# Optimization experiments

Measured on AMD Instinct MI355X. Metric: run time of the kernel, lower is better.

The kernel has to match this reference:

```python
import jax, jax.numpy as jnp
from jax import lax
import numpy as np

D_MODEL = 2048
BATCH = 1
SEQ = 16384
DEPTH = 2

D_FF = 5632
NORM_EPS = 1e-6
NEG = -1e30

A_HEADS = 4
A_DQK = 128
A_DV = 256
A_WIDTH = A_HEADS * A_DV
A_CHUNK = 64

B_HEADS = 8
B_Q_LORA = 384
B_KV_LORA = 256
B_NOPE = 128
B_ROPE = 64
B_DV = 128
B_QBLOCK = 128
ROPE_BASE = 10000.0

C_WIDTH = 1024
C_BLOCKS = 8
C_BLOCK_DIM = C_WIDTH // C_BLOCKS
C_CONV = 4
C_POW = 8.0

N_BRANCH = 3
BR_WIDTH = 1024

IN_SPLITS = (A_HEADS * A_DQK, A_HEADS * A_DQK, A_WIDTH, A_HEADS, A_HEADS, A_WIDTH,
             B_Q_LORA, B_KV_LORA, B_ROPE,
             C_WIDTH,
             N_BRANCH * D_MODEL)
N_IN = sum(IN_SPLITS)


def rmsnorm(x, g):
    xf = x.astype(jnp.float32)
    y = xf * lax.rsqrt(jnp.mean(xf * xf, axis=-1, keepdims=True) + NORM_EPS)
    return (y * g.astype(jnp.float32)).astype(x.dtype)


def swiglu(x, w_gate, w_up, w_down):
    return (jax.nn.silu(x @ w_gate) * (x @ w_up)) @ w_down


def apply_rope(x, cos, sin):
    xf = x.astype(jnp.float32)
    x1, x2 = jnp.split(xf, 2, axis=-1)
    return jnp.concatenate([x1 * cos - x2 * sin, x1 * sin + x2 * cos], axis=-1).astype(x.dtype)


def _to_chunks(t):
    b, s, h = t.shape[:3]
    t = t.reshape((b, s // A_CHUNK, A_CHUNK, h) + t.shape[3:])
    perm = (1, 0, 3, 2) + tuple(range(4, t.ndim))
    return t.transpose(perm)


def mlstm_chunkwise(q, k, v, i_pre, f_pre):
    b, s, h, _ = q.shape
    qf = q.astype(jnp.float32) * (A_DQK ** -0.5)
    kf = k.astype(jnp.float32)
    vf = v.astype(jnp.float32)
    log_i = i_pre.astype(jnp.float32)
    log_f = jax.nn.log_sigmoid(f_pre.astype(jnp.float32))
    xs = (_to_chunks(qf), _to_chunks(kf), _to_chunks(vf), _to_chunks(log_i), _to_chunks(log_f))
    causal = jnp.tril(jnp.ones((A_CHUNK, A_CHUNK), dtype=bool))

    def step(carry, inp):
        c_prev, n_prev, m_prev = carry
        qc, kc, vc, ic, lfc = inp
        bcum = jnp.cumsum(lfc, axis=-1)
        b_tot = bcum[..., -1]
        d_intra = bcum[..., :, None] - bcum[..., None, :] + ic[..., None, :]
        d_intra = jnp.where(causal, d_intra, NEG)
        d_inter = bcum + m_prev[..., None]
        m_t = jnp.maximum(jnp.max(d_intra, axis=-1), d_inter)
        w_intra = jnp.exp(d_intra - m_t[..., None])
        w_inter = jnp.exp(d_inter - m_t)
        sc = jnp.einsum('bhtd,bhsd->bhts', qc, kc) * w_intra
        num = (jnp.einsum('bhts,bhsv->bhtv', sc, vc)
               + w_inter[..., None] * jnp.einsum('bhtd,bhdv->bhtv', qc, c_prev))
        den = jnp.sum(sc, axis=-1) + w_inter * jnp.einsum('bhtd,bhd->bht', qc, n_prev)
        h_out = num / jnp.maximum(jnp.abs(den), jnp.exp(-m_t))[..., None]
        d_state = b_tot[..., None] - bcum + ic
        m_new = jnp.maximum(b_tot + m_prev, jnp.max(d_state, axis=-1))
        w_state = jnp.exp(d_state - m_new[..., None])
        w_prev = jnp.exp(b_tot + m_prev - m_new)
        c_new = w_prev[..., None, None] * c_prev + jnp.einsum('bhs,bhsd,bhsv->bhdv', w_state, kc, vc)
        n_new = w_prev[..., None] * n_prev + jnp.einsum('bhs,bhsd->bhd', w_state, kc)
        return (c_new, n_new, m_new), h_out

    init = (jnp.zeros((b, h, A_DQK, A_DV), jnp.float32),
            jnp.zeros((b, h, A_DQK), jnp.float32),
            jnp.full((b, h), NEG, jnp.float32))
    _, hs = lax.scan(step, init, xs)
    return hs.transpose(1, 0, 3, 2, 4).reshape(b, s, h, A_DV)


def mla_attention(q, k, v):
    b, s, h, dk = q.shape
    nb = s // B_QBLOCK
    scale = (B_NOPE + B_ROPE) ** -0.5
    qb = q.reshape(b, nb, B_QBLOCK, h, dk).transpose(1, 0, 2, 3, 4)
    kpos = jnp.arange(s)

    def block(args):
        qblk, start = args
        sc = jnp.einsum('bqhd,bkhd->bhqk', qblk, k).astype(jnp.float32) * scale
        qpos = start + jnp.arange(B_QBLOCK)
        sc = jnp.where(kpos[None, :] <= qpos[:, None], sc, NEG)
        p = jax.nn.softmax(sc, axis=-1)
        return jnp.einsum('bhqk,bkhd->bqhd', p.astype(v.dtype), v)

    out = lax.map(block, (qb, jnp.arange(nb) * B_QBLOCK))
    return out.transpose(1, 0, 2, 3, 4).reshape(b, s, h * B_DV)


def causal_depthwise_conv(x, w, bias):
    y = lax.conv_general_dilated(x, w[:, None, :].astype(x.dtype), window_strides=(1,),
                                 padding=[(C_CONV - 1, 0)],
                                 dimension_numbers=('NWC', 'WIO', 'NWC'),
                                 feature_group_count=x.shape[-1])
    return y + bias


def rg_lru(x, w_a, b_a, w_x, b_x, lam):
    b, s, c = x.shape
    xb = x.reshape(b, s, C_BLOCKS, C_BLOCK_DIM)
    r = jax.nn.sigmoid(jnp.einsum('bsnd,nde->bsne', xb, w_a).reshape(b, s, c) + b_a).astype(jnp.float32)
    gi = jax.nn.sigmoid(jnp.einsum('bsnd,nde->bsne', xb, w_x).reshape(b, s, c) + b_x).astype(jnp.float32)
    log_a = -C_POW * r * jax.nn.softplus(-lam.astype(jnp.float32))
    a = jnp.exp(log_a)
    u = jnp.sqrt(-jnp.expm1(2.0 * log_a)) * (gi * x.astype(jnp.float32))

    def combine(left, right):
        a1, b1 = left
        a2, b2 = right
        return a1 * a2, a2 * b1 + b2

    _, h = lax.associative_scan(combine, (a, u), axis=1)
    return h.astype(x.dtype)


def hybrid_layer(x, cos, sin, ffn1_norm, ffn1_w_gate, ffn1_w_up, ffn1_w_down, mix_norm, w_in,
                 mlstm_gate_bias, mlstm_out_norm, mla_q_norm, mla_w_uq, mla_kv_norm, mla_w_ukv,
                 lru_conv_w, lru_conv_b, lru_w_a, lru_b_a, lru_w_x, lru_b_x, lru_lambda,
                 w_branch, w_out, ffn2_norm, ffn2_w_gate, ffn2_w_up, ffn2_w_down):
    b, s, _ = x.shape
    x = x + 0.5 * swiglu(rmsnorm(x, ffn1_norm), ffn1_w_gate, ffn1_w_up, ffn1_w_down)

    u = rmsnorm(x, mix_norm)
    proj = u @ w_in
    offsets = np.cumsum(IN_SPLITS)[:-1].tolist()
    (a_q, a_k, a_v, a_i, a_f, a_o, b_cq, b_ckv, b_kr, c_x, gates) = jnp.split(proj, offsets, axis=-1)

    h_a = mlstm_chunkwise(a_q.reshape(b, s, A_HEADS, A_DQK), a_k.reshape(b, s, A_HEADS, A_DQK),
                          a_v.reshape(b, s, A_HEADS, A_DV),
                          a_i + mlstm_gate_bias[:A_HEADS], a_f + mlstm_gate_bias[A_HEADS:])
    h_a = rmsnorm(h_a, mlstm_out_norm.reshape(A_HEADS, A_DV)).reshape(b, s, A_WIDTH)
    y_a = (jax.nn.sigmoid(a_o.astype(jnp.float32)) * h_a).astype(x.dtype)

    q = (rmsnorm(b_cq, mla_q_norm) @ mla_w_uq).reshape(b, s, B_HEADS, B_NOPE + B_ROPE)
    q_nope, q_rope = jnp.split(q, [B_NOPE], axis=-1)
    q_rope = apply_rope(q_rope, cos[None, :, None, :], sin[None, :, None, :])
    kv = (rmsnorm(b_ckv, mla_kv_norm) @ mla_w_ukv).reshape(b, s, B_HEADS, B_NOPE + B_DV)
    k_nope, v_b = jnp.split(kv, [B_NOPE], axis=-1)
    k_rope = apply_rope(b_kr, cos[None], sin[None])
    k_b = jnp.concatenate([k_nope, jnp.broadcast_to(k_rope[:, :, None, :], (b, s, B_HEADS, B_ROPE))], axis=-1)
    q_b = jnp.concatenate([q_nope, q_rope], axis=-1)
    y_b = mla_attention(q_b, k_b, v_b)

    xc = causal_depthwise_conv(c_x, lru_conv_w, lru_conv_b)
    y_c = rg_lru(xc, lru_w_a, lru_b_a, lru_w_x, lru_b_x, lru_lambda)

    branches = jnp.stack([y_a, y_b, y_c], axis=2)
    proj_b = jnp.einsum('bsjc,jcd->bsjd', branches, w_branch)
    g = jax.nn.sigmoid(gates.reshape(b, s, N_BRANCH, D_MODEL))
    z = jnp.sum(g * proj_b, axis=2)
    x = x + z @ w_out

    x = x + 0.5 * swiglu(rmsnorm(x, ffn2_norm), ffn2_w_gate, ffn2_w_up, ffn2_w_down)
    return x


def setup_inputs(seed: int = 0) -> dict:
    key = jax.random.key(seed)
    ks = jax.random.split(key, 32)
    f32 = jnp.float32
    L = DEPTH

    def nrm(k, shape, fan_in):
        return jax.random.normal(k, shape, f32) * (fan_in ** -0.5)

    def gain(k, shape):
        return 1.0 + 0.01 * jax.random.normal(k, shape, f32)

    f_bias = jnp.linspace(3.0, 6.0, A_HEADS, dtype=f32)[None, :] + 0.01 * jax.random.normal(ks[7], (L, A_HEADS), f32)
    i_bias = 0.1 * jax.random.normal(ks[8], (L, A_HEADS), f32)
    a8 = jax.random.uniform(ks[20], (L, C_WIDTH), f32, 0.9, 0.999)
    a_base = a8 ** (1.0 / C_POW)
    lam = jnp.log(a_base) - jnp.log1p(-a_base)
    return {
        "x": jax.random.normal(ks[0], (BATCH, SEQ, D_MODEL), f32),
        "ffn1_norm": gain(ks[1], (L, D_MODEL)),
        "ffn1_w_gate": nrm(ks[2], (L, D_MODEL, D_FF), D_MODEL),
        "ffn1_w_up": nrm(ks[3], (L, D_MODEL, D_FF), D_MODEL),
        "ffn1_w_down": nrm(ks[4], (L, D_FF, D_MODEL), D_FF),
        "mix_norm": gain(ks[5], (L, D_MODEL)),
        "w_in": nrm(ks[6], (L, D_MODEL, N_IN), D_MODEL),
        "mlstm_gate_bias": jnp.concatenate([i_bias, f_bias], axis=-1),
        "mlstm_out_norm": gain(ks[9], (L, A_WIDTH)),
        "mla_q_norm": gain(ks[10], (L, B_Q_LORA)),
        "mla_w_uq": nrm(ks[11], (L, B_Q_LORA, B_HEADS * (B_NOPE + B_ROPE)), B_Q_LORA),
        "mla_kv_norm": gain(ks[12], (L, B_KV_LORA)),
        "mla_w_ukv": nrm(ks[13], (L, B_KV_LORA, B_HEADS * (B_NOPE + B_DV)), B_KV_LORA),
        "lru_conv_w": nrm(ks[14], (L, C_CONV, C_WIDTH), C_CONV),
        "lru_conv_b": 0.01 * jax.random.normal(ks[15], (L, C_WIDTH), f32),
        "lru_w_a": nrm(ks[16], (L, C_BLOCKS, C_BLOCK_DIM, C_BLOCK_DIM), C_BLOCK_DIM),
        "lru_b_a": 0.01 * jax.random.normal(ks[17], (L, C_WIDTH), f32),
        "lru_w_x": nrm(ks[18], (L, C_BLOCKS, C_BLOCK_DIM, C_BLOCK_DIM), C_BLOCK_DIM),
        "lru_b_x": 0.01 * jax.random.normal(ks[19], (L, C_WIDTH), f32),
        "lru_lambda": lam,
        "w_branch": nrm(ks[21], (L, N_BRANCH, BR_WIDTH, D_MODEL), BR_WIDTH),
        "w_out": nrm(ks[22], (L, D_MODEL, D_MODEL), D_MODEL),
        "ffn2_norm": gain(ks[23], (L, D_MODEL)),
        "ffn2_w_gate": nrm(ks[24], (L, D_MODEL, D_FF), D_MODEL),
        "ffn2_w_up": nrm(ks[25], (L, D_MODEL, D_FF), D_MODEL),
        "ffn2_w_down": nrm(ks[26], (L, D_FF, D_MODEL), D_FF),
        "final_norm": gain(ks[27], (D_MODEL,)),
    }


def reference(x, ffn1_norm, ffn1_w_gate, ffn1_w_up, ffn1_w_down, mix_norm, w_in,
              mlstm_gate_bias, mlstm_out_norm, mla_q_norm, mla_w_uq, mla_kv_norm, mla_w_ukv,
              lru_conv_w, lru_conv_b, lru_w_a, lru_b_a, lru_w_x, lru_b_x, lru_lambda,
              w_branch, w_out, ffn2_norm, ffn2_w_gate, ffn2_w_up, ffn2_w_down, final_norm):
    s = x.shape[1]
    pos = jnp.arange(s, dtype=jnp.float32)
    inv_freq = jnp.power(ROPE_BASE, -jnp.arange(0, B_ROPE, 2, dtype=jnp.float32) / B_ROPE)
    ang = pos[:, None] * inv_freq[None, :]
    cos, sin = jnp.cos(ang), jnp.sin(ang)
    for l in range(DEPTH):
        x = hybrid_layer(x, cos, sin, ffn1_norm[l], ffn1_w_gate[l], ffn1_w_up[l], ffn1_w_down[l],
                         mix_norm[l], w_in[l], mlstm_gate_bias[l], mlstm_out_norm[l],
                         mla_q_norm[l], mla_w_uq[l], mla_kv_norm[l], mla_w_ukv[l],
                         lru_conv_w[l], lru_conv_b[l], lru_w_a[l], lru_b_a[l], lru_w_x[l], lru_b_x[l],
# ... rest of the reference not shown
```

## Files before the change

kernel.hip:

```cpp
#include <hip/hip_runtime.h>
#include <hip/hip_cooperative_groups.h>
#include <cstdio>
#include <cstdint>
namespace cg = cooperative_groups;

#define DI __device__ __forceinline__
#define LAS __attribute__((address_space(3)))
typedef unsigned short bf16_t;
typedef short bf16x8 __attribute__((ext_vector_type(8)));
typedef short s16x4 __attribute__((ext_vector_type(4)));
typedef float f32x2 __attribute__((ext_vector_type(2)));
typedef float f32x4 __attribute__((ext_vector_type(4)));
typedef float f32x16 __attribute__((ext_vector_type(16)));
typedef unsigned u32x2 __attribute__((ext_vector_type(2)));
typedef unsigned u32x4 __attribute__((ext_vector_type(4)));
typedef __bf16 bf16x2_t __attribute__((ext_vector_type(2)));

constexpr int S = 16384, DM = 2048, FF = 5632, NIN = 10952, NP = 11008;
constexpr float EPS = 1e-6f;
constexpr int PC_Q = 0, PC_K = 512, PC_V = 1024, PC_O = 2048, PC_CQ = 3072, PC_CKV = 3456, PC_KR = 3712, PC_CX = 3776, PC_G = 4800, PC_I = 10944, PC_F = 10948;
constexpr float MQS = 0.08838834764831845f;
constexpr float AQS = 0.07216878364870322f * 1.4426950408889634f;

constexpr size_t MiB = 1u << 20;
constexpr size_t WS_TAB = 0;
constexpr size_t WS_SMALL = 4 * MiB;
constexpr size_t WS_WFFGU = 12 * MiB;
constexpr size_t WS_WFFD = 56 * MiB;
constexpr size_t WS_WIN = 78 * MiB;
constexpr size_t WS_WUQ = 121 * MiB;
constexpr size_t WS_WUKV = 123 * MiB;
constexpr size_t WS_WLRU = 124 * MiB;
constexpr size_t WS_WBR = 125 * MiB;
constexpr size_t WS_WOUT = 137 * MiB;
constexpr size_t WS_XN = 145 * MiB;
constexpr size_t WS_P = 209 * MiB;
constexpr size_t WS_Q = 553 * MiB;
constexpr size_t WS_KN = 601 * MiB;
constexpr size_t WS_VT = 633 * MiB;
constexpr size_t WS_Y = 665 * MiB;
constexpr size_t WS_XC = 761 * MiB;
constexpr size_t WS_CS = 793 * MiB;
constexpr size_t WS_END = 857 * MiB;
constexpr int SM_BT = 0, SM_MC = 1024, SM_MPREV = 2048, SM_DN = 4096  , SM_CA = 4096 + 131072  , SM_CH = SM_CA + 262144, SM_CARRY = SM_CH + 262144, SM_SP = SM_CARRY + 262144;

__device__ const float INVF[32] = {1.0f, 0.7498942613601685f, 0.5623413324356079f, 0.4216965138912201f, 0.3162277638912201f, 0.23713737726211548f, 0.17782793939113617f, 0.133352130651474f, 0.10000000149011612f, 0.07498941570520401f, 0.05623413249850273f, 0.04216965287923813f, 0.03162277489900589f, 0.023713737726211548f, 0.017782794311642647f, 0.01333521492779255f, 0.009999999776482582f, 0.007498941849917173f, 0.005623413249850273f, 0.0042169648222625256f, 0.003162277629598975f, 0.00237137358635664f, 0.0017782794311642647f, 0.0013335214462131262f, 0.0010000000474974513f, 0.0007498942431993783f, 0.000562341301701963f, 0.0004216965171508491f, 0.0003162277571391314f, 0.00023713737027719617f, 0.00017782794020604342f, 0.0001333521504420787f};

DI int opaque_tid() { int t = threadIdx.x; asm volatile("" : "+v"(t)); return t; }
DI float bf2f(bf16_t v) { return __uint_as_float((unsigned)v << 16); }
DI float bflo(unsigned w) { return __uint_as_float(w << 16); }
DI float bfhi(unsigned w) { return __uint_as_float(w & 0xffff0000u); }
DI unsigned pk2(float lo, float hi) { f32x2 v = {lo, hi}; bf16x2_t b = __builtin_convertvector(v, bf16x2_t); return __builtin_bit_cast(unsigned, b); }
DI bf16_t f2bf(float f) { return (bf16_t)(pk2(f, 0.f) & 0xffffu); }
DI float wave_sum(float v) {
#pragma unroll
    for (int o = 1; o < 64; o <<= 1) v += __shfl_xor(v, o);
    return v;
}
DI float wave_max(float v) {
#pragma unroll
    for (int o = 1; o < 64; o <<= 1) v = fmaxf(v, __shfl_xor(v, o));
    return v;
}
DI float wave_incl_scan(float v, int lane) {
#pragma unroll
    for (int o = 1; o < 64; o <<= 1) { const float n = __shfl_up(v, o); if (lane >= o) v += n; }
    return v;
}
DI float sigmoidf_(float x) { return 1.f / (1.f + __expf(-x)); }
DI float logsigmoid_(float x) { return fminf(x, 0.f) - log1pf(expf(-fabsf(x))); }
DI f32x16 mfma32(bf16x8 a, bf16x8 b, f32x16 c) { return __builtin_amdgcn_mfma_f32_32x32x16_bf16(a, b, c, 0, 0, 0); }
DI int crow(int r, int h) { return (r & 3) + 8 * (r >> 2) + 4 * h; }
DI int pi32(int m) { return (m & ~12) | ((m & 4) << 1) | ((m & 8) >> 1); }
typedef short v4i16_t __attribute__((ext_vector_type(4)));
DI s16x4 tr16(LAS const unsigned char* p) { return __builtin_bit_cast(s16x4, __builtin_amdgcn_ds_read_tr16_b64_v4i16((LAS v4i16_t*)p)); }
DI bf16x8 tr_frag(LAS const unsigned char* p, int rs) {
    const s16x4 lo = tr16(p), hi = tr16(p + 4 * rs);
    return __builtin_shufflevector(lo, hi, 0, 1, 2, 3, 4, 5, 6, 7);
}
DI bf16x8 pack8(float a0, float a1, float a2, float a3, float a4, float a5, float a6, float a7) {
    u32x4 w; w.x = pk2(a0, a1); w.y = pk2(a2, a3); w.z = pk2(a4, a5); w.w = pk2(a6, a7); return __builtin_bit_cast(bf16x8, w);
}

namespace pg8 {
constexpr int BM = 256, BK = 64, HALF = 128, HTB = HALF * BK * 2, STAGE_BYTES = 8 * HTB, NXCD = 8, WGM = 8;
DI int lds_byte(int r, int c) { const int st = (r >> 4) * 2 + (c >> 5), rr = r & 15, cc = c & 31, ob = rr * 64 + cc * 2; return st * 1024 + (ob ^ (((ob >> 9) & 1) << 5)); }
DI void stage_rc(int b, int& R, int& C) { const int st = b / 1024, sb = b % 1024, swz = sb ^ (((sb >> 9) & 1) << 5); R = (st >> 1) * 16 + swz / 64; C = (st & 1) * 32 + (swz % 64) / 2; }
DI int perm32(int rho) { const int n = rho >> 4, i = rho & 15; return 8 * (i >> 2) + 4 * n + (i & 3); }
struct Unit { int pm, pn; };
struct Gemm { const bf16_t* A; const bf16_t* Bt; int M, N, K, lda, ldb, apn; };
struct StaticOrder {
    int nM, nN, nwg, G, c;
    DI void init(int M, int N, int G_, int c_) { nM = M / BM; nN = N / BM; nwg = nM * nN; G = G_; c = c_; }
    DI bool next(int i, Unit& u) const {
        const long L = (long)i * G + c; if (L >= nwg) return false;
        int wgid = (int)L; { const int q = nwg / NXCD, r = nwg % NXCD, xcd = wgid % NXCD, off = wgid / NXCD; wgid = (xcd < r ? xcd * (q + 1) : r * (q + 1) + (xcd - r) * q) + off; }
        const int nig = WGM * nN, gid = wgid / nig, fm = gid * WGM, gsz = (nM - fm) < WGM ? (nM - fm) : WGM;
        u.pm = fm + ((wgid % nig) % gsz); u.pn = (wgid % nig) / gsz; return true;
    }
};
template <class Epi>
DI void gemm_phase(LAS unsigned char* lds, const Gemm g, const StaticOrder& S, const Epi& E) {
    const int tid = opaque_tid(), wid = __builtin_amdgcn_readfirstlane(tid >> 6), lane = tid & 63, wr = wid >> 2, wc = wid & 3, fr = lane & 15, fq = lane >> 4;
    int K = g.K; asm volatile("" : "+s"(K)); const int nt = K / BK;
    unsigned voffA[2], voffB[2];
#pragma unroll
    for (int i = 0; i < 2; ++i) { int R, C; stage_rc(tid * 16 + i * 8192, R, C); const int Rb = Epi::PERM ? ((R & ~31) + perm32(R & 31)) : R;
        voffA[i] = (unsigned)(R * g.lda + C) * 2u; voffB[i] = (unsigned)(Rb * g.ldb + C) * 2u; }
    const size_t kstep = (size_t)(BK * 2);
    const size_t hstepA = (size_t)HALF * g.lda * 2, hstepB = (size_t)HALF * g.ldb * 2;
    const unsigned ldsw = (unsigned)wid * 1024u;
    const int aoff = lds_byte(wr * 64 + fr, fq * 8), boff = lds_byte(wc * 32 + fr, fq * 8);
#define PG8_SA(b, h) (((b) * 2 + (h)) * HTB)
#define PG8_SB(b, h) ((4 + (b) * 2 + (h)) * HTB)
#define PG8_STAGE(bufoff, gbase, voff) do { _Pragma("unroll") for (int _i = 0; _i < 2; ++_i) \
        __builtin_amdgcn_global_load_lds((const unsigned*)((const char*)(gbase) + (voff)[_i]), (LAS unsigned*)(lds + (bufoff) + ldsw + _i * 8192), 16, 0, 0); } while (0)
#define PG8_LDA(dst, b, h) do { _Pragma("unroll") for (int m = 0; m < 4; ++m) _Pragma("unroll") for (int k = 0; k < 2; ++k) dst[m][k] = *(const LAS bf16x8*)(lds + PG8_SA(b, h) + aoff + m * 2048 + k * 1024); } while (0)
#define PG8_LDB(dst, b, h) do { _Pragma("unroll") for (int n = 0; n < 2; ++n) _Pragma("unroll") for (int k = 0; k < 2; ++k) dst[n][k] = *(const LAS bf16x8*)(lds + PG8_SB(b, h) + boff + n * 2048 + k * 1024); } while (0)
#define PG8_MMA(ai, bj, At, Bt) do { __builtin_amdgcn_s_setprio(1); _Pragma("unroll") for (int m = 0; m < 4; ++m) _Pragma("unroll") for (int n = 0; n < 2; ++n) _Pragma("unroll") for (int k = 0; k < 2; ++k) \
        acc[ai][bj][m][n] = __builtin_amdgcn_mfma_f32_16x16x32_bf16(Bt[n][k], At[m][k], acc[ai][bj][m][n], 0, 0, 0); __builtin_amdgcn_s_setprio(0); } while (0)
#define PG8_WAIT_V(n) asm volatile("s_waitcnt vmcnt(" #n ")" ::: "memory")
#define PG8_WAIT_L(n) asm volatile("s_waitcnt lgkmcnt(" #n ")" ::: "memory")
#define PG8_BAR __builtin_amdgcn_s_barrier()
#define PG8_SCHED __builtin_amdgcn_sched_barrier(0)
#define PG8_APTR(u) ((const char*)g.A + (size_t)(u).pm * 2 * hstepA + (size_t)(u).pn * (size_t)g.apn * 2)
#define PG8_BPTR(u) ((const char*)g.Bt + (size_t)(u).pn * 2 * hstepB)
    Unit cur, nxt; int ui = 0;
    if (!S.next(0, cur)) return;
    f32x4 acc[2][2][4][2];
#pragma unroll
    for (int a = 0; a < 2; ++a)
#pragma unroll
        for (int b = 0; b < 2; ++b)
#pragma unroll
            for (int m = 0; m < 4; ++m)
#pragma unroll
                for (int n = 0; n < 2; ++n) acc[a][b][m][n] = (f32x4){0.f, 0.f, 0.f, 0.f};
    bf16x8 At[4][2], B0[2][2], B1[2][2];
    const char* cA = PG8_APTR(cur); const char* cB = PG8_BPTR(cur);
    PG8_STAGE(PG8_SB(0, 0), cB, voffB); PG8_STAGE(PG8_SB(0, 1), cB + hstepB, voffB); PG8_STAGE(PG8_SA(0, 0), cA, voffA); PG8_STAGE(PG8_SA(0, 1), cA + hstepA, voffA);
    if (wr == 1) PG8_BAR;
    PG8_WAIT_V(2); PG8_BAR;
    PG8_STAGE(PG8_SB(1, 0), cB + kstep, voffB); PG8_STAGE(PG8_SA(1, 0), cA + kstep, voffA); PG8_STAGE(PG8_SB(1, 1), cB + hstepB + kstep, voffB);
    PG8_WAIT_V(6); PG8_BAR;
    for (;;) {
        const bool has_next = S.next(ui + 1, nxt);
        const char* nA = has_next ? PG8_APTR(nxt) : cA; const char* nB = has_next ? PG8_BPTR(nxt) : cB;
        for (int t = 0; t < nt; t += 2) {
            const bool last = (t == nt - 2);
            const char* a1 = cA + (size_t)(t + 1) * kstep;
            const char* a2 = last ? nA : cA + (size_t)(t + 2) * kstep; const char* b2 = last ? nB : cB + (size_t)(t + 2) * kstep;
            const char* a3 = a2 + kstep; const char* b3 = b2 + kstep;
            PG8_LDB(B0, 0, 0); PG8_LDB(B1, 0, 1); PG8_SCHED; PG8_LDA(At, 0, 0); PG8_STAGE(PG8_SA(1, 1), a1 + hstepA, voffA);
            PG8_WAIT_V(8); PG8_WAIT_L(0); PG8_BAR; PG8_MMA(0, 0, At, B0); PG8_MMA(0, 1, At, B1); PG8_BAR; PG8_SCHED;
            PG8_LDA(At, 0, 1); PG8_STAGE(PG8_SB(0, 0), b2, voffB); PG8_STAGE(PG8_SB(0, 1), b2 + hstepB, voffB); PG8_STAGE(PG8_SA(0, 0), a2, voffA);
            PG8_WAIT_V(8); PG8_WAIT_L(0); PG8_BAR; PG8_MMA(1, 0, At, B0); PG8_MMA(1, 1, At, B1); PG8_BAR; PG8_SCHED;
            PG8_LDB(B0, 1, 0); PG8_LDB(B1, 1, 1); PG8_SCHED; PG8_LDA(At, 1, 0); PG8_STAGE(PG8_SA(0, 1), a2 + hstepA, voffA);
            PG8_WAIT_V(8); PG8_WAIT_L(0); PG8_BAR; PG8_MMA(0, 0, At, B0); PG8_MMA(0, 1, At, B1); PG8_BAR; PG8_SCHED;
            PG8_LDA(At, 1, 1); PG8_STAGE(PG8_SB(1, 0), b3, voffB); PG8_STAGE(PG8_SB(1, 1), b3 + hstepB, voffB); PG8_STAGE(PG8_SA(1, 0), a3, voffA);
            PG8_WAIT_V(8); PG8_WAIT_L(0); PG8_BAR; PG8_MMA(1, 0, At, B0); PG8_MMA(1, 1, At, B1); PG8_BAR; PG8_SCHED;
        }
        if (wr == 0) PG8_BAR;
        E(acc, cur, wr, wc, fr, fq);
        if (!has_next) break;
#pragma unroll
        for (int a = 0; a < 2; ++a)
#pragma unroll
            for (int b = 0; b < 2; ++b)
#pragma unroll
                for (int m = 0; m < 4; ++m)
#pragma unroll
                    for (int n = 0; n < 2; ++n) acc[a][b][m][n] = (f32x4){0.f, 0.f, 0.f, 0.f};
        cur = nxt; cA = nA; cB = nB; ++ui;
        if (wr == 1) PG8_BAR;
    }
    PG8_WAIT_V(0);
    PG8_BAR;
#undef PG8_SA
#undef PG8_SB
#undef PG8_STAGE
#undef PG8_LDA
#undef PG8_LDB
#undef PG8_MMA
#undef PG8_WAIT_V
#undef PG8_WAIT_L
#undef PG8_BAR
#undef PG8_SCHED
#undef PG8_APTR
#undef PG8_BPTR
}

typedef f32x4 Acc[2][2][4][2];
struct EpiStore {
    static constexpr bool PERM = true;
    bf16_t* O; int ldc;
    DI void operator()(const Acc& acc, const Unit& u, int wr, int wc, int fr, int fq) const {
// ... 339 lines not shown
        f32x16 st0, st1;
#pragma unroll
        for (int i = 0; i < 16; ++i) { st0[i] = 0.f; st1[i] = 0.f; }
#pragma unroll
        for (int ks = 0; ks < 8; ++ks) { const bf16x8 a0 = *(const LAS bf16x8*)(Ks + pr * 272 + (16 * ks + 8 * h) * 2); st0 = mfma32(a0, qf[ks], st0);
            if (tb) { const bf16x8 a1 = *(const LAS bf16x8*)(Ks + (32 + pr) * 272 + (16 * ks + 8 * h) * 2); st1 = mfma32(a1, qf[ks], st1); } }
        const float bt = sbc[t];
        float mx = -1e30f;
#pragma unroll
        for (int i = 0; i < 16; ++i) { const int s = 16 * (i >> 3) + 8 * h + (i & 7); if (s <= t) mx = fmaxf(mx, sav[s]); if (tb) mx = fmaxf(mx, (s + 32 <= t) ? sav[s + 32] : -1e30f); }
        mx = fmaxf(mx, __shfl_xor(mx, 32));
        const float mt = bt + fmaxf(mprev, mx);
        float den = 0.f;
#pragma unroll
        for (int i = 0; i < 16; ++i) { const int s = 16 * (i >> 3) + 8 * h + (i & 7);
            const float w0 = (s <= t) ? expf(bt + sav[s] - mt) * MQS : 0.f; st0[i] *= w0; den += st0[i];
            const float w1 = (tb && (s + 32 <= t)) ? expf(bt + sav[s + 32] - mt) * MQS : 0.f; st1[i] *= w1; den += st1[i]; }
        den += __shfl_xor(den, 32);
        float qn = 0.f;
#pragma unroll
        for (int ks = 0; ks < 8; ++ks)
#pragma unroll
            for (int j = 0; j < 8; ++j) qn += bf2f((bf16_t)qf[ks][j]) * snp[16 * ks + 8 * h + j];
        qn += __shfl_xor(qn, 32);
        const float wi = expf(bt + mprev - mt) * MQS;
        den += wi * qn;
        const float dinv = 1.f / fmaxf(fabsf(den), expf(-mt));
        bf16x8 pf[4];
        pf[0] = pack8(st0[0], st0[1], st0[2], st0[3], st0[4], st0[5], st0[6], st0[7]); pf[1] = pack8(st0[8], st0[9], st0[10], st0[11], st0[12], st0[13], st0[14], st0[15]);
        pf[2] = pack8(st1[0], st1[1], st1[2], st1[3], st1[4], st1[5], st1[6], st1[7]); pf[3] = pack8(st1[8], st1[9], st1[10], st1[11], st1[12], st1[13], st1[14], st1[15]);
        float hv[2][16]; float ss = 0.f;
#pragma unroll
        for (int db = 0; db < 2; ++db) { const int dvb = 2 * dvq + db;
            f32x16 a1, a2;
#pragma unroll
            for (int i = 0; i < 16; ++i) { a1[i] = 0.f; a2[i] = 0.f; }
#pragma unroll
            for (int sb = 0; sb < 2; ++sb)
#pragma unroll
                for (int kk = 0; kk < 2; ++kk) { if (sb <= tb) { const bf16x8 vf = tr_frag(Vs + (32 * sb + 16 * kk + 8 * h + q4) * 576 + (32 * dvb + 16 * blk) * 2 + 8 * p4, 576); a1 = mfma32(vf, pf[2 * sb + kk], a1); } }
            const bf16_t* cp = CS + (size_t)uid * 32768 + (32 * dvb + l31) * 128 + 8 * h;
#pragma unroll
            for (int ks = 0; ks < 8; ++ks) { const bf16x8 cf = *(const bf16x8*)(cp + 16 * ks); a2 = mfma32(cf, qf[ks], a2); }
#pragma unroll
            for (int i = 0; i < 16; ++i) { const float v = (a1[i] + wi * a2[i]) * dinv; hv[db][i] = v; ss += v * v; }
        }
        ss += __shfl_xor(ss, 32);
        if (h == 0) sx[(tb * 4 + dvq) * 32 + l31] = ss;
        __syncthreads();
        const float tot = (sx[(tb * 4 + 0) * 32 + l31] + sx[(tb * 4 + 1) * 32 + l31]) + (sx[(tb * 4 + 2) * 32 + l31] + sx[(tb * 4 + 3) * 32 + l31]);
        const float rstd = 1.f / sqrtf(tot * (1.f / 256.f) + EPS);
#pragma unroll
        for (int db = 0; db < 2; ++db)
#pragma unroll
            for (int g = 0; g < 4; ++g) { const int col = hh * 256 + 32 * (2 * dvq + db) + 8 * g + 4 * h;
                const f32x4 gn = *(const f32x4*)(onorm + col); const u32x2 og = *(const u32x2*)(P + (row0 + t) * NP + PC_O + col);
                const float o0 = hv[db][4 * g] * rstd * gn.x * sigmoidf_(bflo(og.x)), o1 = hv[db][4 * g + 1] * rstd * gn.y * sigmoidf_(bfhi(og.x));
                const float o2 = hv[db][4 * g + 2] * rstd * gn.z * sigmoidf_(bflo(og.y)), o3 = hv[db][4 * g + 3] * rstd * gn.w * sigmoidf_(bfhi(og.y));
                u32x2 w; w.x = pk2(o0, o1); w.y = pk2(o2, o3); *(u32x2*)(Y + (row0 + t) * 3072 + col) = w; }
        __syncthreads();
    }
}

DI void attn_unit(LAS unsigned char* smem, int hh, int qb, const bf16_t* Q, const bf16_t* KN, const bf16_t* P, const bf16_t* VT, bf16_t* Y) {
    const int tid = opaque_tid(), lane = tid & 63, wid = __builtin_amdgcn_readfirstlane(tid >> 6), l31 = lane & 31, h = lane >> 5;
    LAS unsigned char* Kb = smem; LAS unsigned char* Vb = smem + 51200;
    const int q0 = qb * 256, qw = q0 + 32 * wid, q = qw + l31, NT = 4 * qb + 4;
    bf16x8 qf[12];
#pragma unroll
    for (int ks = 0; ks < 12; ++ks) qf[ks] = *(const bf16x8*)(Q + (size_t)q * 1536 + hh * 192 + 16 * ks + 8 * h);
    f32x16 o[4];
#pragma unroll
    for (int d = 0; d < 4; ++d)
#pragma unroll
        for (int i = 0; i < 16; ++i) o[d][i] = 0.f;
    float mrun = -1e30f, lrun = 0.f;
    const bf16_t* ksrc[3]; size_t kstr[3]; int kdst[3];
#pragma unroll
    for (int i = 0; i < 3; ++i) { const int id = tid + 512 * i, row = id / 24, ch = id - row * 24;
        if (ch < 16) { ksrc[i] = KN + (size_t)row * 1024 + hh * 128 + 8 * ch; kstr[i] = (size_t)64 * 1024; } else { ksrc[i] = P + (size_t)row * NP + PC_KR + 8 * (ch - 16); kstr[i] = (size_t)64 * NP; }
        kdst[i] = row * 400 + ch * 16; }
    const bf16_t* vsrc[2]; int vdst[2];
#pragma unroll
    for (int i = 0; i < 2; ++i) { const int id = tid + 512 * i, d = id >> 3, ch = id & 7; vsrc[i] = VT + (size_t)(hh * 128 + d) * S + 8 * ch; vdst[i] = d * 144 + ch * 16; }
    u32x4 kr[3], vr[2];
#pragma unroll
    for (int i = 0; i < 3; ++i) kr[i] = *(const u32x4*)(ksrc[i]);
#pragma unroll
    for (int i = 0; i < 2; ++i) vr[i] = *(const u32x4*)(vsrc[i]);
#pragma unroll
    for (int i = 0; i < 3; ++i) *(LAS u32x4*)(Kb + kdst[i]) = kr[i];
#pragma unroll
    for (int i = 0; i < 2; ++i) *(LAS u32x4*)(Vb + vdst[i]) = vr[i];
    __syncthreads();
    const int koff = pi32(l31) * 400 + 16 * h, voff = l31 * 144 + 16 * h;
    for (int t = 0; t < NT; ++t) {
        const int cur = t & 1;
        if (t + 1 < NT) {
#pragma unroll
            for (int i = 0; i < 3; ++i) kr[i] = *(const u32x4*)(ksrc[i] + (size_t)(t + 1) * kstr[i]);
#pragma unroll
            for (int i = 0; i < 2; ++i) vr[i] = *(const u32x4*)(vsrc[i] + (size_t)(t + 1) * 64);
        }
        if (64 * t <= qw + 31) {
            LAS const unsigned char* kb = Kb + cur * 25600 + koff; LAS const unsigned char* vb = Vb + cur * 18432 + voff;
            f32x16 s0, s1;
#pragma unroll
            for (int i = 0; i < 16; ++i) { s0[i] = 0.f; s1[i] = 0.f; }
#pragma unroll
            for (int ks = 0; ks < 12; ++ks) { const bf16x8 a0 = *(const LAS bf16x8*)(kb + ks * 32), a1 = *(const LAS bf16x8*)(kb + 32 * 400 + ks * 32); s0 = mfma32(a0, qf[ks], s0); s1 = mfma32(a1, qf[ks], s1); }
            if (64 * t + 63 > qw) {
#pragma unroll
                for (int i = 0; i < 16; ++i) { const int kv = 64 * t + 16 * (i >> 3) + 8 * h + (i & 7); if (kv > q) s0[i] = -1e30f; if (kv + 32 > q) s1[i] = -1e30f; }
            }
            float mx = fmaxf(s0[0], s1[0]);
#pragma unroll
            for (int i = 1; i < 16; ++i) mx = fmaxf(mx, fmaxf(s0[i], s1[i]));
            mx = fmaxf(mx, __shfl_xor(mx, 32));
            const float mnew = fmaxf(mrun, mx), alpha = __builtin_amdgcn_exp2f(mrun - mnew);
            mrun = mnew;
            float rs = 0.f;
#pragma unroll
            for (int i = 0; i < 16; ++i) { s0[i] = __builtin_amdgcn_exp2f(s0[i] - mnew); s1[i] = __builtin_amdgcn_exp2f(s1[i] - mnew); rs += s0[i] + s1[i]; }
            lrun = lrun * alpha + rs;
#pragma unroll
            for (int d = 0; d < 4; ++d)
#pragma unroll
                for (int i = 0; i < 16; ++i) o[d][i] *= alpha;
            bf16x8 pf[4];
            pf[0] = pack8(s0[0], s0[1], s0[2], s0[3], s0[4], s0[5], s0[6], s0[7]); pf[1] = pack8(s0[8], s0[9], s0[10], s0[11], s0[12], s0[13], s0[14], s0[15]);
            pf[2] = pack8(s1[0], s1[1], s1[2], s1[3], s1[4], s1[5], s1[6], s1[7]); pf[3] = pack8(s1[8], s1[9], s1[10], s1[11], s1[12], s1[13], s1[14], s1[15]);
#pragma unroll
            for (int d = 0; d < 4; ++d)
#pragma unroll
                for (int kk = 0; kk < 4; ++kk) { const bf16x8 vf = *(const LAS bf16x8*)(vb + d * 32 * 144 + kk * 32); o[d] = mfma32(vf, pf[kk], o[d]); }
        }
        if (t + 1 < NT) {
#pragma unroll
            for (int i = 0; i < 3; ++i) *(LAS u32x4*)(Kb + (cur ^ 1) * 25600 + kdst[i]) = kr[i];
#pragma unroll
            for (int i = 0; i < 2; ++i) *(LAS u32x4*)(Vb + (cur ^ 1) * 18432 + vdst[i]) = vr[i];
        }
        __syncthreads();
    }
    lrun += __shfl_xor(lrun, 32);
    const float inv = 1.f / lrun;
    bf16_t* yp = Y + (size_t)q * 3072 + 1024 + hh * 128 + 4 * h;
#pragma unroll
    for (int d = 0; d < 4; ++d)
#pragma unroll
        for (int g = 0; g < 4; ++g) { u32x2 w; w.x = pk2(o[d][4 * g] * inv, o[d][4 * g + 1] * inv); w.y = pk2(o[d][4 * g + 2] * inv, o[d][4 * g + 3] * inv); *(u32x2*)(yp + 32 * d + 8 * g) = w; }
}

struct Params { const float* in[27]; float* out; unsigned char* ws; };

__global__ void __launch_bounds__(512, 2) mega_fwd(Params p) {
    extern __shared__ __attribute__((aligned(16))) unsigned char smem_raw[];
    LAS unsigned char* smem = (LAS unsigned char*)smem_raw;
    cg::grid_group grid = cg::this_grid();
    const int G = gridDim.x, bx = blockIdx.x;
    unsigned char* ws = p.ws;
    f32x2* TAB = (f32x2*)(ws + WS_TAB); float* SMALL = (float*)(ws + WS_SMALL);
    bf16_t* WFFGU = (bf16_t*)(ws + WS_WFFGU); bf16_t* WFFD = (bf16_t*)(ws + WS_WFFD); bf16_t* WIN = (bf16_t*)(ws + WS_WIN); bf16_t* WUQ = (bf16_t*)(ws + WS_WUQ);
    bf16_t* WUKV = (bf16_t*)(ws + WS_WUKV); bf16_t* WLRU = (bf16_t*)(ws + WS_WLRU); bf16_t* WBR = (bf16_t*)(ws + WS_WBR); bf16_t* WOUT = (bf16_t*)(ws + WS_WOUT);
    bf16_t* XN = (bf16_t*)(ws + WS_XN); bf16_t* P = (bf16_t*)(ws + WS_P); bf16_t* Hb = P; bf16_t* Qb = (bf16_t*)(ws + WS_Q); bf16_t* KN = (bf16_t*)(ws + WS_KN);
    bf16_t* VT = (bf16_t*)(ws + WS_VT); bf16_t* Y = (bf16_t*)(ws + WS_Y); bf16_t* XC = (bf16_t*)(ws + WS_XC); bf16_t* CS = (bf16_t*)(ws + WS_CS);

    for (int i = bx * 512 + opaque_tid(); i < S * 32; i += G * 512) { const int t = i >> 5, j = i & 31; const float ang = (float)t * INVF[j];
        double r = (double)ang * 0.15915494309189535; r -= __builtin_floor(r); const float fr = (float)r;
        TAB[i] = (f32x2){__builtin_amdgcn_cosf(fr), __builtin_amdgcn_sinf(fr)}; }

#pragma unroll 1
    for (int hl = 0; hl < 4; ++hl) {
        const int l = hl >> 1, second = hl & 1;
        const float* xin = hl == 0 ? p.in[0] : p.out;
        {
            const int nmat = second ? 3 : 26; int rot = 0;
#pragma unroll 1
            for (int mi = 0; mi < nmat; ++mi) {
                const float* src; int K, N, map; bf16_t* dst;
                if (mi == 0) { src = p.in[second ? 23 : 2] + (size_t)l * DM * FF; K = DM; N = FF; map = 1; dst = WFFGU; }
                else if (mi == 1) { src = p.in[second ? 24 : 3] + (size_t)l * DM * FF; K = DM; N = FF; map = 2; dst = WFFGU; }
                else if (mi == 2) { src = p.in[second ? 25 : 4] + (size_t)l * DM * FF; K = FF; N = DM; map = 0; dst = WFFD; }
                else if (mi == 3) { src = p.in[6] + (size_t)l * DM * NIN; K = DM; N = NIN; map = 3; dst = WIN; }
                else if (mi == 4) { src = p.in[10] + (size_t)l * 384 * 1536; K = 384; N = 1536; map = 4; dst = WUQ; }
                else if (mi == 5) { src = p.in[12] + (size_t)l * 256 * 2048; K = 256; N = 2048; map = 5; dst = WUKV; }
                else if (mi < 22) { const int k = mi - 6, n = k >> 1, wx = k & 1; src = p.in[wx ? 17 : 15] + (size_t)l * 131072 + n * 16384; K = 128; N = 128; map = 0; dst = WLRU + (size_t)(n * 256 + wx * 128) * 128; }
                else if (mi < 25) { const int j = mi - 22; src = p.in[20] + (size_t)l * 3 * 1024 * 2048 + (size_t)j * 1024 * 2048; K = 1024; N = 2048; map = 0; dst = WBR + (size_t)j * 2048 * 1024; }
                else { src = p.in[21] + (size_t)l * DM * DM; K = DM; N = DM; map = 0; dst = WOUT; }
                convert_mat(src, K, N, dst, map, rot);
            }
            rmsnorm_rows(xin, p.in[second ? 22 : 1] + l * DM, XN);
        }
        grid.sync();
        { pg8::Gemm g{XN, WFFGU, S, 2 * FF, DM, DM, DM, 0}; pg8::StaticOrder so; so.init(S, 2 * FF, G, bx); pg8::EpiSwiglu E{Hb}; pg8::gemm_phase(smem, g, so, E); }
        grid.sync();
        { pg8::Gemm g{Hb, WFFD, S, DM, FF, FF, FF, 0}; pg8::StaticOrder so; so.init(S, DM, G, bx); pg8::EpiRes E{xin, p.out, 0.5f}; pg8::gemm_phase(smem, g, so, E); }
        grid.sync();
        if (!second) {
            const float* gbias = p.in[7] + l * 8;
            rmsnorm_rows(p.out, p.in[5] + l * DM, XN);
            grid.sync();
            { pg8::Gemm g{XN, WIN, S, NP, DM, DM, DM, 0}; pg8::StaticOrder so; so.init(S, NP, G, bx); pg8::EpiStore E{P, NP}; pg8::gemm_phase(smem, g, so, E); }
            grid.sync();
            if (bx == G - 1) { const float* lam = p.in[19] + l * 1024; for (int ch = opaque_tid(); ch < 1024; ch += 512) SMALL[SM_SP + ch] = -8.f * log1pf(expf(-lam[ch])); }
            mlstm_a(smem, P, gbias, CS, SMALL);
            prep_rows(P, p.in[9] + l * 384, p.in[11] + l * 256, p.in[13] + l * 4096, p.in[14] + l * 1024, TAB, XC);
            grid.sync();
            mlstm_b(smem, CS, SMALL);
            { pg8::Gemm g{P + PC_CQ, WUQ, S, 1536, 384, NP, 384, 0}; pg8::StaticOrder so; so.init(S, 1536, G, bx); pg8::EpiQ E{Qb, TAB}; pg8::gemm_phase(smem, g, so, E); }
#pragma unroll 1
            for (int gi = 0; gi < 2; ++gi) {
                pg8::Gemm g; pg8::StaticOrder so; pg8::EpiStore E;
                if (gi == 0) { g = pg8::Gemm{P + PC_CKV, WUKV, S, 1024, 256, NP, 256, 0}; so.init(S, 1024, G, bx); E = pg8::EpiStore{KN, 1024}; }
                else { g = pg8::Gemm{WUKV + 1024 * 256, P + PC_CKV, 1024, S, 256, 256, NP, 0}; so.init(1024, S, G, bx); E = pg8::EpiStore{VT, S}; }
                pg8::gemm_phase(smem, g, so, E);
            }
            { pg8::Gemm g{XC, WLRU, S, 2048, 128, 1024, 128, 128}; pg8::StaticOrder so; so.init(S, 2048, G, bx); pg8::EpiLru E{XC, P + PC_CX, p.in[16] + l * 1024, p.in[18] + l * 1024, SMALL + SM_SP}; pg8::gemm_phase(smem, g, so, E); }
            grid.sync();
            mlstm_c(smem, P, gbias, p.in[8] + l * 1024, CS, SMALL, Y);
            lru_p1(P + PC_CX, XC, SMALL + SM_CA, SMALL + SM_CH);
            grid.sync();
            lru_p2(SMALL + SM_CA, SMALL + SM_CH, SMALL + SM_CARRY);
            for (int item = bx; item < 256; item += G) { const int hh = item & 7, pp = item >> 3;
#pragma unroll 1
                for (int half = 0; half < 2; ++half) attn_unit(smem, hh, half ? 63 - pp : pp, Qb, KN, P, VT, Y); }
            grid.sync();
            lru_p3(P + PC_CX, XC, SMALL + SM_CARRY, Y);
#pragma unroll 1
            for (int j = 0; j < 3; ++j) {
                if (j == 2) grid.sync();
                pg8::Gemm g{Y + j * 1024, WBR + (size_t)j * 2048 * 1024, S, DM, 1024, 3072, 1024, 0}; pg8::StaticOrder so; so.init(S, DM, G, bx); pg8::EpiMerge E{XN, P + PC_G + j * 2048, j == 0}; pg8::gemm_phase(smem, g, so, E);
            }
            grid.sync();
            { pg8::Gemm g{XN, WOUT, S, DM, DM, DM, DM, 0}; pg8::StaticOrder so; so.init(S, DM, G, bx); pg8::EpiRes E{p.out, p.out, 1.0f}; pg8::gemm_phase(smem, g, so, E); }
            grid.sync();
        }
    }
    final_norm_rows(p.out, p.in[26]);
}

constexpr int LDS_BYTES = 143360;

extern "C" void kernel_launch(void* const* d_in, const int* in_sizes, int n_in, void* d_out, int out_size, void* d_ws, size_t ws_size, hipStream_t stream) {
    static int grid = 0;
    if (grid == 0) {
        if (n_in != 27 || out_size != S * DM || ws_size < WS_END) { fprintf(stderr, "kernel_launch: unexpected problem (n_in %d out %d ws %zu, need %zu)\n", n_in, out_size, ws_size, (size_t)WS_END); grid = -1; return; }
        int dev = 0, cus = 0, per_cu = 0;
        hipGetDevice(&dev); hipDeviceGetAttribute(&cus, hipDeviceAttributeMultiprocessorCount, dev);
        if (hipFuncSetAttribute((const void*)mega_fwd, hipFuncAttributeMaxDynamicSharedMemorySize, LDS_BYTES) != hipSuccess) { fprintf(stderr, "kernel_launch: hipFuncSetAttribute failed\n"); grid = -1; return; }
        if (hipOccupancyMaxActiveBlocksPerMultiprocessor(&per_cu, (const void*)mega_fwd, 512, LDS_BYTES) != hipSuccess || per_cu < 1) { fprintf(stderr, "kernel_launch: occupancy query says %d\n", per_cu); per_cu = 1; }
        (void)hipGetLastError();
        grid = cus * (per_cu > 1 ? 1 : per_cu);
    }
    if (grid < 0) return;
    Params p{};
    for (int i = 0; i < 27; ++i) p.in[i] = (const float*)d_in[i];
    p.out = (float*)d_out; p.ws = (unsigned char*)d_ws;
    void* args[] = {&p};
    hipError_t e = hipLaunchCooperativeKernel((const void*)mega_fwd, dim3(grid), dim3(512), args, LDS_BYTES, stream);
    if (e != hipSuccess) fprintf(stderr, "cooperative launch failed: %s (grid %d)\n", hipGetErrorString(e), grid);
}
```

Baseline: 10.15 ms.

## Replace cooperative grid syncs with hierarchical per-XCD atomic barrier

Swaps most cg grid.sync calls in the persistent megakernel for a custom two-level barrier. Blocks first arrive on a per-XCD counter, then one representative per XCD arrives on a top-level counter, with generation counters, explicit release/acquire fences and a spin timeout. The aim is to cut cross-die atomic traffic and barrier latency over roughly a dozen syncs per layer. The cost is an extra memset per launch, and correctness depends on fence ordering; a timeout break could silently skip a sync.

```diff
diff --git a/kernel.hip b/kernel.hip
--- a/kernel.hip
+++ b/kernel.hip
@@ -42,6 +42,7 @@
 constexpr size_t WS_XC = 761 * MiB;
 constexpr size_t WS_CS = 793 * MiB;
 constexpr size_t WS_END = 857 * MiB;
+constexpr size_t WS_CTL = 11 * MiB, CTL_BYTES = 16384;
 constexpr int SM_BT = 0, SM_MC = 1024, SM_MPREV = 2048, SM_DN = 4096  , SM_CA = 4096 + 131072  , SM_CH = SM_CA + 262144, SM_CARRY = SM_CH + 262144, SM_SP = SM_CARRY + 262144;
 
 __device__ const float INVF[32] = {1.0f, 0.7498942613601685f, 0.5623413324356079f, 0.4216965138912201f, 0.3162277638912201f, 0.23713737726211548f, 0.17782793939113617f, 0.133352130651474f, 0.10000000149011612f, 0.07498941570520401f, 0.05623413249850273f, 0.04216965287923813f, 0.03162277489900589f, 0.023713737726211548f, 0.017782794311642647f, 0.01333521492779255f, 0.009999999776482582f, 0.007498941849917173f, 0.005623413249850273f, 0.0042169648222625256f, 0.003162277629598975f, 0.00237137358635664f, 0.0017782794311642647f, 0.0013335214462131262f, 0.0010000000474974513f, 0.0007498942431993783f, 0.000562341301701963f, 0.0004216965171508491f, 0.0003162277571391314f, 0.00023713737027719617f, 0.00017782794020604342f, 0.0001333521504420787f};
@@ -687,6 +688,68 @@
         for (int g = 0; g < 4; ++g) { u32x2 w; w.x = pk2(o[d][4 * g] * inv, o[d][4 * g + 1] * inv); w.y = pk2(o[d][4 * g + 2] * inv, o[d][4 * g + 3] * inv); *(u32x2*)(yp + 32 * d + 8 * g) = w; }
 }
 
+
+#define XB_TMO      128
+#define XB_XCNT(j)  (256  + 64 * (j))
+#define XB_XSUB(j)  (1280 + 64 * (j))
+#define XB_XGEN(j)  (2304 + 64 * (j))
+#define XB_TOP      3328
+#define XB_TOPGEN   3392
+#define XCD_BAR_WORDS 3456
+#define XB_SPIN_CAP (1u << 23)
+DI unsigned xb_ld(unsigned* p)              { return __hip_atomic_load(p, __ATOMIC_RELAXED, __HIP_MEMORY_SCOPE_AGENT); }
+DI unsigned xb_add(unsigned* p, unsigned v) { return __hip_atomic_fetch_add(p, v, __ATOMIC_RELAXED, __HIP_MEMORY_SCOPE_AGENT); }
+DI unsigned xb_xcc_id() { return (unsigned)__builtin_amdgcn_s_getreg((3 << 11) | 20) & 0xFu; }
+#define XB_SPIN(cond, bar) do { unsigned _sp = 0; while (cond) { __builtin_amdgcn_s_sleep(1); \
+    if ((++_sp & 255u) == 0u) { if (xb_ld(&(bar)[XB_TMO])) break; if (_sp > XB_SPIN_CAP) { atomicAdd(&(bar)[XB_TMO], 1u); break; } } } } while (0)
+struct XcdBarrier { unsigned* bar; unsigned x; volatile LAS unsigned* st; };
+DI XcdBarrier xcd_barrier_post(unsigned* bar, volatile LAS unsigned* st) {
+    XcdBarrier b; b.bar = bar; b.x = xb_xcc_id(); b.st = st;
+    if (threadIdx.x == 0) (void)xb_add(&bar[XB_XCNT(b.x)], 1u);
+    return b;
+}
+DI void xcd_barrier_complete(unsigned* bar, unsigned x, unsigned& nloc, unsigned& nx) {
+    const unsigned G = gridDim.x * gridDim.y * gridDim.z;
+    unsigned sum, cnt, mine, sp = 0u;
+    for (;;) {
+        sum = 0u; cnt = 0u; mine = 0u;
+#pragma unroll
+        for (unsigned j = 0; j < 16; ++j) { const unsigned c = xb_ld(&bar[XB_XCNT(j)]); sum += c; cnt += (c > 0u) ? 1u : 0u; mine = (j == x) ? c : mine; }
+        if (sum == G) break;
+        __builtin_amdgcn_s_sleep(1);
+        if ((++sp & 255u) == 0u) { if (xb_ld(&bar[XB_TMO])) break; if (sp > XB_SPIN_CAP) { atomicAdd(&bar[XB_TMO], 1u); break; } }
+    }
+    nloc = mine > 0u ? mine : 1u; nx = cnt > 0u ? cnt : 1u;
+}
+DI void xcd_barrier(const XcdBarrier& b) {
+    asm volatile("s_waitcnt vmcnt(0)" ::: "memory");
+    __syncthreads();
+    if (threadIdx.x == 0) {
+        unsigned* bar = b.bar;
+        __builtin_amdgcn_s_waitcnt(0);
+        unsigned nloc = b.st[0], nx = b.st[1];
+        if (nloc == 0u) { xcd_barrier_complete(bar, b.x, nloc, nx); b.st[0] = nloc; b.st[1] = nx; }
+        const unsigned old = xb_add(&bar[XB_XSUB(b.x)], 1u);
+        const unsigned gen = old / nloc;
+        if (old + 1u == (gen + 1u) * nloc) {
+            __builtin_amdgcn_fence(__ATOMIC_RELEASE, "agent");
+            asm volatile("s_waitcnt vmcnt(0)" ::: "memory");
+            const unsigned og = xb_add(&bar[XB_TOP], 1u);
+            const unsigned tg = og / nx;
+            if (og + 1u == (tg + 1u) * nx) xb_add(&bar[XB_TOPGEN], 1u);
+            else XB_SPIN(xb_ld(&bar[XB_TOPGEN]) == tg, bar);
+            __builtin_amdgcn_fence(__ATOMIC_ACQUIRE, "agent");
+            xb_add(&bar[XB_XGEN(b.x)], 1u);
+            asm volatile("s_waitcnt vmcnt(0)" ::: "memory");
+        } else {
+            XB_SPIN(xb_ld(&bar[XB_XGEN(b.x)]) == gen, bar);
+            __builtin_amdgcn_fence(__ATOMIC_ACQUIRE, "agent");
+            asm volatile("s_waitcnt vmcnt(0)" ::: "memory");
+        }
+    }
+    __syncthreads();
+}
+
 struct Params { const float* in[27]; float* out; unsigned char* ws; };
 
 __global__ void __launch_bounds__(512, 2) mega_fwd(Params p) {
@@ -694,6 +757,9 @@
     LAS unsigned char* smem = (LAS unsigned char*)smem_raw;
     cg::grid_group grid = cg::this_grid();
     const int G = gridDim.x, bx = blockIdx.x;
+    { const int t0 = opaque_tid(); if (t0 < 128) ((LAS unsigned*)(smem + 131072))[t0] = 0u; }
+    __syncthreads();
+    XcdBarrier bar = xcd_barrier_post((unsigned*)(p.ws + WS_CTL), (volatile LAS unsigned*)(smem + 131072) + 8);
     unsigned char* ws = p.ws;
     f32x2* TAB = (f32x2*)(ws + WS_TAB); float* SMALL = (float*)(ws + WS_SMALL);
     bf16_t* WFFGU = (bf16_t*)(ws + WS_WFFGU); bf16_t* WFFD = (bf16_t*)(ws + WS_WFFD); bf16_t* WIN = (bf16_t*)(ws + WS_WIN); bf16_t* WUQ = (bf16_t*)(ws + WS_WUQ);
@@ -727,21 +793,21 @@
             }
             rmsnorm_rows(xin, p.in[second ? 22 : 1] + l * DM, XN);
         }
-        grid.sync();
+        if (hl == 0) grid.sync(); else xcd_barrier(bar);
         { pg8::Gemm g{XN, WFFGU, S, 2 * FF, DM, DM, DM, 0}; pg8::StaticOrder so; so.init(S, 2 * FF, G, bx); pg8::EpiSwiglu E{Hb}; pg8::gemm_phase(smem, g, so, E); }
-        grid.sync();
+        xcd_barrier(bar);
         { pg8::Gemm g{Hb, WFFD, S, DM, FF, FF, FF, 0}; pg8::StaticOrder so; so.init(S, DM, G, bx); pg8::EpiRes E{xin, p.out, 0.5f}; pg8::gemm_phase(smem, g, so, E); }
-        grid.sync();
+        xcd_barrier(bar);
         if (!second) {
             const float* gbias = p.in[7] + l * 8;
             rmsnorm_rows(p.out, p.in[5] + l * DM, XN);
-            grid.sync();
+            xcd_barrier(bar);
             { pg8::Gemm g{XN, WIN, S, NP, DM, DM, DM, 0}; pg8::StaticOrder so; so.init(S, NP, G, bx); pg8::EpiStore E{P, NP}; pg8::gemm_phase(smem, g, so, E); }
-            grid.sync();
+            xcd_barrier(bar);
             if (bx == G - 1) { const float* lam = p.in[19] + l * 1024; for (int ch = opaque_tid(); ch < 1024; ch += 512) SMALL[SM_SP + ch] = -8.f * log1pf(expf(-lam[ch])); }
             mlstm_a(smem, P, gbias, CS, SMALL);
             prep_rows(P, p.in[9] + l * 384, p.in[11] + l * 256, p.in[13] + l * 4096, p.in[14] + l * 1024, TAB, XC);
-            grid.sync();
+            xcd_barrier(bar);
             mlstm_b(smem, CS, SMALL);
             { pg8::Gemm g{P + PC_CQ, WUQ, S, 1536, 384, NP, 384, 0}; pg8::StaticOrder so; so.init(S, 1536, G, bx); pg8::EpiQ E{Qb, TAB}; pg8::gemm_phase(smem, g, so, E); }
 #pragma unroll 1
@@ -752,24 +818,24 @@
                 pg8::gemm_phase(smem, g, so, E);
             }
             { pg8::Gemm g{XC, WLRU, S, 2048, 128, 1024, 128, 128}; pg8::StaticOrder so; so.init(S, 2048, G, bx); pg8::EpiLru E{XC, P + PC_CX, p.in[16] + l * 1024, p.in[18] + l * 1024, SMALL + SM_SP}; pg8::gemm_phase(smem, g, so, E); }
-            grid.sync();
+            xcd_barrier(bar);
             mlstm_c(smem, P, gbias, p.in[8] + l * 1024, CS, SMALL, Y);
             lru_p1(P + PC_CX, XC, SMALL + SM_CA, SMALL + SM_CH);
-            grid.sync();
+            xcd_barrier(bar);
             lru_p2(SMALL + SM_CA, SMALL + SM_CH, SMALL + SM_CARRY);
             for (int item = bx; item < 256; item += G) { const int hh = item & 7, pp = item >> 3;
 #pragma unroll 1
                 for (int half = 0; half < 2; ++half) attn_unit(smem, hh, half ? 63 - pp : pp, Qb, KN, P, VT, Y); }
-            grid.sync();
+            xcd_barrier(bar);
             lru_p3(P + PC_CX, XC, SMALL + SM_CARRY, Y);
 #pragma unroll 1
             for (int j = 0; j < 3; ++j) {
-                if (j == 2) grid.sync();
+                if (j == 2) xcd_barrier(bar);
                 pg8::Gemm g{Y + j * 1024, WBR + (size_t)j * 2048 * 1024, S, DM, 1024, 3072, 1024, 0}; pg8::StaticOrder so; so.init(S, DM, G, bx); pg8::EpiMerge E{XN, P + PC_G + j * 2048, j == 0}; pg8::gemm_phase(smem, g, so, E);
             }
-            grid.sync();
+            xcd_barrier(bar);
             { pg8::Gemm g{XN, WOUT, S, DM, DM, DM, DM, 0}; pg8::StaticOrder so; so.init(S, DM, G, bx); pg8::EpiRes E{p.out, p.out, 1.0f}; pg8::gemm_phase(smem, g, so, E); }
-            grid.sync();
+            xcd_barrier(bar);
         }
     }
     final_norm_rows(p.out, p.in[26]);
@@ -789,6 +855,7 @@
         grid = cus * (per_cu > 1 ? 1 : per_cu);
     }
     if (grid < 0) return;
+    if (hipMemsetAsync((char*)d_ws + WS_CTL, 0, CTL_BYTES, stream) != hipSuccess) { fprintf(stderr, "kernel_launch: memset failed\n"); return; }
     Params p{};
     for (int i = 0; i < 27; ++i) p.in[i] = (const float*)d_in[i];
     p.out = (float*)d_out; p.ws = (unsigned char*)d_ws;
```

Result: faster. 9.694 ms (-4.5%).
